# Kernel optimization log

Hardware: AMD Instinct MI355X
Metric: run time of the kernel (lower is better)

The kernel has to match this reference:

```python
import jax
import jax.numpy as jnp
from jax import lax
import numpy as np

D_MODEL = 1024
BATCH = 16
SEQ = 256
DEPTH = 4
DEC_BATCH = 4
DEC_SEQ = 2048
PAST_LEN = 256

GRID_W = 64
N_MIXERS = 3
N_POOL = len(range(0, DEPTH, N_MIXERS))
N_MLA = len(range(1, DEPTH, N_MIXERS))
N_NA = len(range(2, DEPTH, N_MIXERS))

POOL_WINDOWS = (2, 4, 8, 16)
POOL_GROUPS = len(POOL_WINDOWS)
POOL_GROUP_DIM = D_MODEL // POOL_GROUPS

MLA_HEADS = 8
QK_NOPE = 128
QK_ROPE = 64
V_HEAD = 128
Q_LORA = D_MODEL // 2
KV_LORA = D_MODEL // 4
MLA_WIDTH = MLA_HEADS * V_HEAD
MLA_SCALE = (QK_NOPE + QK_ROPE) ** -0.5

NA_HEADS = 16
NA_HEAD_DIM = 64
NA_WIDTH = NA_HEADS * NA_HEAD_DIM
NA_WIN_R = 8
NA_WIN_C = 16
NA_Q_COLS = 16
NA_K_COLS = 2 * NA_WIN_C
NA_SCALE = NA_HEAD_DIM ** -0.5

Q_BLOCK = 128
ROPE_BASE = 10000.0
LN_EPS = 1e-5
RMS_EPS = 1e-6
NEG_INF = -1e30
DEEPNORM_ALPHA = (2 * DEPTH) ** 0.25
DEEPNORM_BETA = (8 * DEPTH) ** -0.25


def layer_norm(x, g, b):
    xf = x.astype(jnp.float32)
    mu = jnp.mean(xf, -1, keepdims=True)
    var = jnp.mean(jnp.square(xf - mu), -1, keepdims=True)
    return ((xf - mu) * lax.rsqrt(var + LN_EPS) * g + b).astype(x.dtype)


def rms_norm(x, g):
    xf = x.astype(jnp.float32)
    return (xf * lax.rsqrt(jnp.mean(xf * xf, -1, keepdims=True) + RMS_EPS) * g).astype(x.dtype)


def adaln(cond, w, b):
    m = jax.nn.silu(cond) @ w + b
    return jnp.split(m[:, None, :], 3, axis=-1)


def axial_rope(x):
    L, dr = x.shape[1], x.shape[-1]
    nf = dr // 4
    inv = ROPE_BASE ** (-jnp.arange(nf, dtype=jnp.float32) / nf)
    t = jnp.arange(L)
    pos = jnp.stack([t // GRID_W, t % GRID_W], -1).astype(jnp.float32)
    ang = pos[:, :, None] * inv
    shape = (1, L) + (1,) * (x.ndim - 3) + (2, nf)
    cos = jnp.cos(ang).reshape(shape)
    sin = jnp.sin(ang).reshape(shape)
    xs = x.astype(jnp.float32).reshape(x.shape[:-1] + (2, 2 * nf))
    x1, x2 = jnp.split(xs, 2, axis=-1)
    out = jnp.concatenate([x1 * cos - x2 * sin, x1 * sin + x2 * cos], -1)
    return out.reshape(x.shape).astype(x.dtype)


def blocked_attention(q, k, v, scale):
    B, Lq, H, dk = q.shape
    nb = Lq // Q_BLOCK
    qb = q.reshape(B, nb, Q_BLOCK, H, dk).transpose(1, 0, 2, 3, 4)

    def one_block(qblk):
        s = jnp.einsum('bqhd,bkhd->bhqk', qblk, k).astype(jnp.float32) * scale
        p = jax.nn.softmax(s, axis=-1)
        return jnp.einsum('bhqk,bkhd->bqhd', p.astype(v.dtype), v)

    o = lax.map(one_block, qb)
    return o.transpose(1, 0, 2, 3, 4).reshape(B, Lq, H, v.shape[-1])


def pool_branch(h, w_in, w_grp, scale, w_out):
    u, z = jnp.split(h @ w_in, 2, axis=-1)
    B, L, _ = u.shape
    ug = u.reshape(B, L, POOL_GROUPS, POOL_GROUP_DIM).astype(jnp.float32)
    csum = jnp.concatenate([jnp.zeros_like(ug[:, :1]), jnp.cumsum(ug, axis=1)], axis=1)
    t = jnp.arange(L)[:, None]
    w = jnp.array(POOL_WINDOWS)[None, :]
    lo = jnp.clip(t - w // 2, 0, L)
    hi = jnp.clip(t + w - w // 2, 0, L)
    gi = jnp.arange(POOL_GROUPS)[None, :]
    win_sum = csum[:, hi, gi] - csum[:, lo, gi]
    cnt = (hi - lo).astype(jnp.float32)[None, :, :, None]
    mixed = (win_sum / cnt - ug).astype(h.dtype)
    mixed = jnp.einsum('blgc,gcd->blgd', mixed, w_grp).reshape(B, L, D_MODEL) * scale
    return (mixed * jax.nn.silu(z)) @ w_out


def mla_inputs(h, w_in, q_norm, w_uq, kv_norm):
    B, L, _ = h.shape
    cq, ckv, kr, z = jnp.split(h @ w_in, [Q_LORA, Q_LORA + KV_LORA, Q_LORA + KV_LORA + QK_ROPE], axis=-1)
    q = (rms_norm(cq, q_norm) @ w_uq).reshape(B, L, MLA_HEADS, QK_NOPE + QK_ROPE)
    return q, rms_norm(ckv, kv_norm), kr, z


def mla_keys_values(ckv, kr, w_ukv):
    B, L, _ = ckv.shape
    kv = (ckv @ w_ukv).reshape(B, L, MLA_HEADS, QK_NOPE + V_HEAD)
    k_nope, v = jnp.split(kv, [QK_NOPE], axis=-1)
    k = jnp.concatenate([k_nope, jnp.broadcast_to(kr[:, :, None, :], (B, L, MLA_HEADS, QK_ROPE))], axis=-1)
    return k, v


def mla_context(h, w_in, q_norm, w_uq, kv_norm, w_ukv, w_out):
    B, L, _ = h.shape
    q, ckv, kr, z = mla_inputs(h, w_in, q_norm, w_uq, kv_norm)
    k, v = mla_keys_values(ckv, kr, w_ukv)
    o = blocked_attention(q, k, v, MLA_SCALE)
    y = (o.reshape(B, L, MLA_WIDTH) * jax.nn.silu(z)) @ w_out
    return y, ckv, kr


def mla_latent(h, ckv_ctx, kr_ctx, w_in, q_norm, w_uq, kv_norm, w_ukv, w_out):
    B, L, _ = h.shape
    q, ckv, kr, z = mla_inputs(h, w_in, q_norm, w_uq, kv_norm)
    q = jnp.concatenate([q[..., :QK_NOPE], axial_rope(q[..., QK_NOPE:])], axis=-1)
    k_ctx, v_ctx = mla_keys_values(ckv_ctx, kr_ctx, w_ukv)
    k_lat, v_lat = mla_keys_values(ckv, axial_rope(kr), w_ukv)
    k = jnp.concatenate([k_ctx, k_lat], axis=1)
    v = jnp.concatenate([v_ctx, v_lat], axis=1)
    o = blocked_attention(q, k, v, MLA_SCALE)
    return (o.reshape(B, L, MLA_WIDTH) * jax.nn.silu(z)) @ w_out


def na_inputs(h, w_in):
    B, L, _ = h.shape
    q, k, v, z = jnp.split(h @ w_in, 4, axis=-1)
    shp = (B, L, NA_HEADS, NA_HEAD_DIM)
    return q.reshape(shp), k.reshape(shp), v.reshape(shp), z


def na_context(h, w_in, w_out):
    B, L, _ = h.shape
    q, k, v, z = na_inputs(h, w_in)
    o = blocked_attention(q, k, v, NA_SCALE)
    y = (o.reshape(B, L, NA_WIDTH) * jax.nn.silu(z)) @ w_out
    return y, k, v


def neighbourhood_attention(q, k, v, k_ctx, v_ctx, rpb):
    B, L, H, dh = q.shape
    rows = L // GRID_W
    kr = min(NA_WIN_R, rows)
    ncb = GRID_W // NA_Q_COLS
    qcols = np.arange(GRID_W).reshape(ncb, NA_Q_COLS)
    cstart = np.clip(qcols - NA_WIN_C // 2, 0, GRID_W - NA_WIN_C)
    bstart = np.clip(np.arange(ncb) * NA_Q_COLS - NA_WIN_C // 2, 0, GRID_W - NA_K_COLS)
    kcols = bstart[:, None] + np.arange(NA_K_COLS)
    col_valid = (kcols[:, None, :] >= cstart[:, :, None]) & (kcols[:, None, :] < cstart[:, :, None] + NA_WIN_C)
    dc_idx = np.clip(kcols[:, None, :] - qcols[:, :, None] + NA_WIN_C - 1, 0, 2 * NA_WIN_C - 2)
    qg = q.reshape(B, rows, GRID_W, H, dh).transpose(1, 0, 2, 3, 4)
    kg = k.reshape(B, rows, GRID_W, H, dh)
    vg = v.reshape(B, rows, GRID_W, H, dh)
    n_loc = kr * NA_K_COLS

    def row_block(args):
        r, q_r = args
        rs = jnp.clip(r - kr // 2, 0, rows - kr)
        kb = lax.dynamic_slice_in_dim(kg, rs, kr, axis=1)[:, :, kcols]
        vb = lax.dynamic_slice_in_dim(vg, rs, kr, axis=1)[:, :, kcols]
        qb = q_r.reshape(B, ncb, NA_Q_COLS, H, dh)
        s_loc = jnp.einsum('bjqhd,bajkhd->bhjqak', qb, kb).astype(jnp.float32) * NA_SCALE
        dr_idx = rs + jnp.arange(kr) - r + NA_WIN_R - 1
        bias = rpb[:, dr_idx[:, None, None, None], dc_idx[None]]
        s_loc = s_loc + bias.transpose(0, 2, 3, 1, 4)[None].astype(jnp.float32)
        s_loc = jnp.where(col_valid[None, None, :, :, None, :], s_loc, NEG_INF)
        s_loc = s_loc.reshape(B, H, ncb, NA_Q_COLS, n_loc)
        s_ctx = jnp.einsum('bjqhd,bchd->bhjqc', qb, k_ctx).astype(jnp.float32) * NA_SCALE
        p = jax.nn.softmax(jnp.concatenate([s_loc, s_ctx], axis=-1), axis=-1).astype(v.dtype)
        p_loc = p[..., :n_loc].reshape(B, H, ncb, NA_Q_COLS, kr, NA_K_COLS)
        o = jnp.einsum('bhjqak,bajkhd->bjqhd', p_loc, vb) + jnp.einsum('bhjqc,bchd->bjqhd', p[..., n_loc:], v_ctx)
        return o.reshape(B, GRID_W, H, dh)

    o = lax.map(row_block, (jnp.arange(rows), qg))
    return o.transpose(1, 0, 2, 3, 4).reshape(B, L, H * dh)


def na_latent(h, k_ctx, v_ctx, w_in, rpb, w_out):
    q, k, v, z = na_inputs(h, w_in)
    o = neighbourhood_attention(q, k, v, k_ctx, v_ctx, rpb)
    return (o * jax.nn.silu(z)) @ w_out


def setup_inputs(seed: int = 0) -> dict:
    key = jax.random.key(seed)
    ks = jax.random.split(key, 25)
    f32 = jnp.float32
    nrm = lambda k, shape, s=1.0: jax.random.normal(k, shape, f32) * s
    D = D_MODEL
    return {
        'x_prompt': nrm(ks[0], (BATCH, SEQ, D)),
        'x_sample': nrm(ks[1], (DEC_BATCH, DEC_SEQ, D)),
        'cache_mla_ckv': nrm(ks[2], (DEC_BATCH, N_MLA, PAST_LEN, KV_LORA)),
        'cache_mla_krope': nrm(ks[3], (DEC_BATCH, N_MLA, PAST_LEN, QK_ROPE)),
        'cache_na_k': nrm(ks[4], (DEC_BATCH, N_NA, PAST_LEN, NA_HEADS, NA_HEAD_DIM)),
        'cache_na_v': nrm(ks[5], (DEC_BATCH, N_NA, PAST_LEN, NA_HEADS, NA_HEAD_DIM)),
        'c': nrm(ks[6], (DEC_BATCH, D)),
        'c_ctx': nrm(ks[7], (D,)),
        'ada_w': nrm(ks[8], (DEPTH, D, 3 * D), 0.5 * D ** -0.5),
        'ada_b': nrm(ks[9], (DEPTH, 3 * D), 0.02),
        'ln_g': 1.0 + nrm(ks[10], (DEPTH, D), 0.02),
        'ln_b': nrm(ks[11], (DEPTH, D), 0.02),
        'pool_w_in': nrm(ks[12], (N_POOL, D, 2 * D), D ** -0.5),
        'pool_w_grp': nrm(ks[13], (N_POOL, POOL_GROUPS, POOL_GROUP_DIM, POOL_GROUP_DIM), POOL_GROUP_DIM ** -0.5),
        'pool_scale': 1.0 + nrm(ks[14], (N_POOL, D), 0.02),
        'pool_w_out': nrm(ks[15], (N_POOL, D, D), DEEPNORM_BETA * D ** -0.5),
        'mla_w_in': nrm(ks[16], (N_MLA, D, Q_LORA + KV_LORA + QK_ROPE + MLA_WIDTH), D ** -0.5),
        'mla_q_norm': 1.0 + nrm(ks[17], (N_MLA, Q_LORA), 0.02),
        'mla_w_uq': nrm(ks[18], (N_MLA, Q_LORA, MLA_HEADS * (QK_NOPE + QK_ROPE)), Q_LORA ** -0.5),
        'mla_kv_norm': 1.0 + nrm(ks[19], (N_MLA, KV_LORA), 0.02),
        'mla_w_ukv': nrm(ks[20], (N_MLA, KV_LORA, MLA_HEADS * (QK_NOPE + V_HEAD)), KV_LORA ** -0.5),
        'mla_w_out': nrm(ks[21], (N_MLA, MLA_WIDTH, D), DEEPNORM_BETA * MLA_WIDTH ** -0.5),
        'na_w_in': nrm(ks[22], (N_NA, D, 4 * NA_WIDTH), D ** -0.5),
        'na_rpb': nrm(ks[23], (N_NA, NA_HEADS, 2 * NA_WIN_R - 1, 2 * NA_WIN_C - 1), 0.1),
        'na_w_out': nrm(ks[24], (N_NA, NA_WIDTH, D), DEEPNORM_BETA * NA_WIDTH ** -0.5),
    }


def reference(x_prompt, x_sample, cache_mla_ckv, cache_mla_krope, cache_na_k, cache_na_v, c, c_ctx,
              ada_w, ada_b, ln_g, ln_b, pool_w_in, pool_w_grp, pool_scale, pool_w_out,
              mla_w_in, mla_q_norm, mla_w_uq, mla_kv_norm, mla_w_ukv, mla_w_out,
              na_w_in, na_rpb, na_w_out):
    yp = x_prompt
    ys = x_sample
# ... rest of the reference not shown
```

## Files before the change

### kernel.hip

```cpp
#include <hip/hip_runtime.h>
#include <hip/hip_cooperative_groups.h>
#include <stdint.h>
#include <string.h>
#include <stdio.h>
namespace cg = cooperative_groups;

#ifndef MULTI_LAUNCH
#define MULTI_LAUNCH 0
#endif

typedef __attribute__((ext_vector_type(8))) short bf16x8;
typedef __attribute__((ext_vector_type(4))) float f32x4;
typedef __attribute__((ext_vector_type(16))) float f32x16;
typedef __attribute__((ext_vector_type(4))) uint32_t u32x4;
typedef unsigned short u16;
#define DI __device__ __forceinline__
#define MFMA32(a, b, c) __builtin_amdgcn_mfma_f32_32x32x16_bf16((a), (b), (c), 0, 0, 0)
#define MFMA16(a, b, c) __builtin_amdgcn_mfma_f32_16x16x32_bf16((a), (b), (c), 0, 0, 0)

constexpr int TC = 4096, TL = 8192, T = 12288;
constexpr int KVR = 4096 + 4 * 2304;
constexpr float LOG2E = 1.4426950408889634f;
constexpr float ALPHA = 1.681792830507429f;
constexpr float MLA_QS = 0.07216878364870323f * LOG2E;
// ... 21 lines not shown
};

DI float bf2f(u16 v) { return __uint_as_float(((uint32_t)v) << 16); }
typedef __attribute__((ext_vector_type(2))) float f32x2;
typedef __attribute__((ext_vector_type(2))) __bf16 bf16x2_t;
DI uint32_t pk2(float a, float b) { f32x2 v = {a, b}; return __builtin_bit_cast(uint32_t, __builtin_convertvector(v, bf16x2_t)); }
DI u16 f2bf(float x) { return (u16)(pk2(x, x) & 0xffffu); }
DI float silu(float v) { return v / (1.f + __expf(-v)); }
DI int cond_of(int t) { return t < TC ? 0 : 1 + ((t - TC) >> 11); }
DI int kvrow_of(int t) { return t < TC ? t : TC + ((t - TC) >> 11) * 2304 + 256 + ((t - TC) & 2047); }
DI int perm16(int key) { const int k = key & 15; return (key & ~15) | (k & 3) | ((k >> 1) & 4) | ((k << 1) & 8); }
DI float wave_sum(float v) {
#pragma unroll
  for (int o = 32; o >= 1; o >>= 1) v += __shfl_xor(v, o);
  return v;
}

#define XB_TMO      128
#define XB_XCNT(j)  (256  + 64 * (j))
#define XB_XSUB(j)  (1280 + 64 * (j))
#define XB_XGEN(j)  (2304 + 64 * (j))
#define XB_TOP      3328
#define XB_TOPGEN   3392
#define XCD_BAR_WORDS 3456
#define XB_SPIN_CAP (1u << 22)
#define LAS __attribute__((address_space(3)))
DI unsigned xb_ld(unsigned* p) { return __hip_atomic_load(p, __ATOMIC_RELAXED, __HIP_MEMORY_SCOPE_AGENT); }
DI unsigned xb_add(unsigned* p, unsigned v) { return __hip_atomic_fetch_add(p, v, __ATOMIC_RELAXED, __HIP_MEMORY_SCOPE_AGENT); }
DI unsigned xb_xcc_id() { return (unsigned)__builtin_amdgcn_s_getreg((3 << 11) | 20) & 0xFu; }
#define XB_SPIN(cond, bar) do { unsigned _sp = 0; while (cond) { __builtin_amdgcn_s_sleep(1); \
    if ((++_sp & 255u) == 0u) { if (xb_ld(&(bar)[XB_TMO])) break; if (_sp > XB_SPIN_CAP) { atomicAdd(&(bar)[XB_TMO], 1u); break; } } } } while (0)
struct XcdBarrier { unsigned* bar; unsigned x; unsigned nloc, nx; };
DI XcdBarrier xcd_barrier_post(unsigned* bar) {
  XcdBarrier b; b.bar = bar; b.x = xb_xcc_id(); b.nloc = 0u; b.nx = 0u;
  if (threadIdx.x == 0) (void)xb_add(&bar[XB_XCNT(b.x)], 1u);
  return b;
}
DI void xcd_barrier_complete(unsigned* bar, unsigned x, unsigned& nloc, unsigned& nx) {
  const unsigned G = gridDim.x * gridDim.y * gridDim.z;
  unsigned sum, cnt, mine, sp = 0u;
  for (;;) {
    sum = 0u; cnt = 0u; mine = 0u;
#pragma unroll
    for (unsigned j = 0; j < 16; ++j) { const unsigned c = xb_ld(&bar[XB_XCNT(j)]); sum += c; cnt += (c > 0u) ? 1u : 0u; mine = (j == x) ? c : mine; }
    if (sum == G) break;
    __builtin_amdgcn_s_sleep(1);
    if ((++sp & 255u) == 0u) { if (xb_ld(&bar[XB_TMO])) break; if (sp > XB_SPIN_CAP) { atomicAdd(&bar[XB_TMO], 1u); break; } }
  }
  nloc = mine > 0u ? mine : 1u; nx = cnt > 0u ? cnt : 1u;
}
DI void xcd_barrier(XcdBarrier& b) {
  asm volatile("s_waitcnt vmcnt(0)" ::: "memory");
  __syncthreads();
  unsigned nloc = b.nloc, nx = b.nx;
  if (threadIdx.x == 0) {
    unsigned* bar = b.bar;
    __builtin_amdgcn_s_waitcnt(0);
    if (nloc == 0u) { xcd_barrier_complete(bar, b.x, nloc, nx); }
    const unsigned old = xb_add(&bar[XB_XSUB(b.x)], 1u);
    const unsigned gen = old / nloc;
    if (old + 1u == (gen + 1u) * nloc) {
      __builtin_amdgcn_fence(__ATOMIC_RELEASE, "agent");
      asm volatile("s_waitcnt vmcnt(0)" ::: "memory");
      const unsigned og = xb_add(&bar[XB_TOP], 1u);
      const unsigned tg = og / nx;
      if (og + 1u == (tg + 1u) * nx) xb_add(&bar[XB_TOPGEN], 1u);
      else XB_SPIN(xb_ld(&bar[XB_TOPGEN]) == tg, bar);
      __builtin_amdgcn_fence(__ATOMIC_ACQUIRE, "agent");
      xb_add(&bar[XB_XGEN(b.x)], 1u);
      asm volatile("s_waitcnt vmcnt(0)" ::: "memory");
    } else {
      XB_SPIN(xb_ld(&bar[XB_XGEN(b.x)]) == gen, bar);
      __builtin_amdgcn_fence(__ATOMIC_ACQUIRE, "agent");
      asm volatile("s_waitcnt vmcnt(0)" ::: "memory");
    }
  }
  if (threadIdx.x < 64) { b.nloc = __builtin_amdgcn_readfirstlane(nloc); b.nx = __builtin_amdgcn_readfirstlane(nx); }
  __syncthreads();
}

template <int MI, class Epi>
DI void gemm_tile(const u16* __restrict__ A, int lda, const u16* __restrict__ Bt, int ldb, int K, int m0, int n0, int nout_off,
                  char* smem, const Epi& epi) {
  constexpr int BM = 64 * MI, ASTG = BM * 128;
  const int tid = threadIdx.x, lane = tid & 63, wid = tid >> 6;
  const int wm = wid >> 1, wn = wid & 1, l31 = lane & 31, lh = lane >> 5;
  char* As = smem;
  char* Bs = smem + 2 * ASTG;
  const int srow = tid >> 3;
  const int scc = ((tid & 7) ^ ((tid >> 4) & 7)) * 8;
  const u16* ag = A + (size_t)(m0 + srow) * lda + scc;
  const u16* bg = Bt + (size_t)(n0 + srow) * ldb + scc;
  LAS char* awr = (LAS char*)(As + wid * 1024);
  LAS char* bwr = (LAS char*)(Bs + wid * 1024);
  f32x16 acc[MI][2];
#pragma unroll
  for (int i = 0; i < MI; i++)
#pragma unroll
    for (int j = 0; j < 2; j++)
#pragma unroll
      for (int r = 0; r < 16; r++) acc[i][j][r] = 0.f;
  __syncthreads();
#pragma unroll
  for (int i = 0; i < 2 * MI; i++)
    __builtin_amdgcn_global_load_lds((const void*)(ag + (size_t)(32 * i) * lda), (LAS void*)(awr + i * 4096), 16, 0, 0);
#pragma unroll
  for (int i = 0; i < 4; i++)
    __builtin_amdgcn_global_load_lds((const void*)(bg + (size_t)(32 * i) * ldb), (LAS void*)(bwr + i * 4096), 16, 0, 0);
  asm volatile("s_waitcnt vmcnt(0)" ::: "memory");
  __syncthreads();
  const int nk = K >> 6;
  const int sw = (l31 >> 1) & 7;
  for (int kt = 0; kt < nk; kt++) {
    const int buf = kt & 1;
    if (kt + 1 < nk) {
#pragma unroll
      for (int i = 0; i < 2 * MI; i++)
        __builtin_amdgcn_global_load_lds((const void*)(ag + (size_t)(32 * i) * lda + (kt + 1) * 64), (LAS void*)(awr + (buf ^ 1) * ASTG + i * 4096), 16, 0, 0);
#pragma unroll
      for (int i = 0; i < 4; i++)
        __builtin_amdgcn_global_load_lds((const void*)(bg + (size_t)(32 * i) * ldb + (kt + 1) * 64), (LAS void*)(bwr + (buf ^ 1) * 16384 + i * 4096), 16, 0, 0);
    }
    const char* as = As + buf * ASTG + (wm * (32 * MI) + l31) * 128;
    const char* bs = Bs + buf * 16384 + (wn * 64 + l31) * 128;
#pragma unroll
    for (int ks = 0; ks < 4; ks++) {
      const int co = ((2 * ks + lh) ^ sw) << 4;
      const bf16x8 b0 = *(const bf16x8*)(bs + co);
      const bf16x8 b1 = *(const bf16x8*)(bs + 32 * 128 + co);
#pragma unroll
      for (int i = 0; i < MI; i++) {
        const bf16x8 a = *(const bf16x8*)(as + i * 32 * 128 + co);
        acc[i][0] = MFMA32(b0, a, acc[i][0]);
        acc[i][1] = MFMA32(b1, a, acc[i][1]);
      }
    }
    asm volatile("s_waitcnt vmcnt(0)" ::: "memory");
    __syncthreads();
  }
#pragma unroll
  for (int i = 0; i < MI; i++)
#pragma unroll
    for (int j = 0; j < 2; j++)
      epi(m0 + wm * (32 * MI) + i * 32 + l31, nout_off + n0 + wn * 64 + j * 32, lh, acc[i][j]);
}

DI void rope_pair(float x1, float x2, int i, float pos, float& o1, float& o2) {
  const float inv = exp2f(-(float)i * (13.287712379549449f / 16.f));
  const float ang = pos * inv;
  const float c = __cosf(ang), s = __sinf(ang);
  o1 = x1 * c - x2 * s;
  o2 = x1 * s + x2 * c;
}

struct EpiPoolG1 {
  u16 *U, *SZ;
  DI void operator()(int m, int nb, int lh, const f32x16& a) const {
#pragma unroll
    for (int g = 0; g < 4; g++) {
      const int n = nb + 8 * g + 4 * lh;
      if (nb < 1024) {
        uint2 v; v.x = pk2(a[4 * g], a[4 * g + 1]); v.y = pk2(a[4 * g + 2], a[4 * g + 3]);
        *(uint2*)(U + (size_t)m * 1024 + n) = v;
      } else {
        uint2 v; v.x = pk2(silu(a[4 * g]), silu(a[4 * g + 1])); v.y = pk2(silu(a[4 * g + 2]), silu(a[4 * g + 3]));
        *(uint2*)(SZ + (size_t)m * 1024 + n - 1024) = v;
      }
    }
  }
};
struct EpiPoolG2 {
  u16* PM; const u16* SZ; const float* scale;
  DI void operator()(int m, int nb, int lh, const f32x16& a) const {
#pragma unroll
    for (int g = 0; g < 4; g++) {
      const int n = nb + 8 * g + 4 * lh;
      const uint2 z = *(const uint2*)(SZ + (size_t)m * 1024 + n);
      const float4 sc = *(const float4*)(scale + n);
      uint2 v;
      v.x = pk2(a[4 * g] * sc.x * bf2f((u16)(z.x & 0xffff)), a[4 * g + 1] * sc.y * bf2f((u16)(z.x >> 16)));
      v.y = pk2(a[4 * g + 2] * sc.z * bf2f((u16)(z.y & 0xffff)), a[4 * g + 3] * sc.w * bf2f((u16)(z.y >> 16)));
      *(uint2*)(PM + (size_t)m * 1024 + n) = v;
    }
  }
};
struct EpiG3 {
  const float *xp, *xs;
  float* out; const float* mod_layer;
  DI void operator()(int m, int nb, int lh, const f32x16& a) const {
    const float* xr = (m < TC) ? xp + (size_t)m * 1024 : xs + (size_t)(m - TC) * 1024;
    const float* gate = mod_layer + cond_of(m) * 3072 + 2048;
#pragma unroll
    for (int g = 0; g < 4; g++) {
      const int n = nb + 8 * g + 4 * lh;
      const float4 x = *(const float4*)(xr + n);
      const float4 gt = *(const float4*)(gate + n);
      float4 r;
      r.x = ALPHA * x.x + gt.x * a[4 * g]; r.y = ALPHA * x.y + gt.y * a[4 * g + 1];
      r.z = ALPHA * x.z + gt.z * a[4 * g + 2]; r.w = ALPHA * x.w + gt.w * a[4 * g + 3];
      *(float4*)(out + (size_t)m * 1024 + n) = r;
    }
  }
};
struct EpiMlaG1 {
  float* RAW; u16* KR; u16* SZ; float* st_kr;
  DI void operator()(int m, int nb, int lh, const f32x16& a) const {
    if (nb >= 1856) return;
    if (nb < 768) {
#pragma unroll
      for (int g = 0; g < 4; g++) {
        const int n = nb + 8 * g + 4 * lh;
        float4 r; r.x = a[4 * g]; r.y = a[4 * g + 1]; r.z = a[4 * g + 2]; r.w = a[4 * g + 3];
        *(float4*)(RAW + (size_t)m * 768 + n) = r;
      }
    } else if (nb < 832) {
      const int off = nb - 768;
      const bool lat = m >= TC;
      const int tt = (m - TC) & 2047;
      const float pos = (off == 0) ? (float)(tt >> 6) : (float)(tt & 63);
      const size_t kr = (size_t)kvrow_of(m) * 64 + off;
#pragma unroll
// ... 322 lines not shown
  const int c = j * 16 + l15;
  const int cstart = min(max(c - 8, 0), 48);
  const u16* kb = p.NK + (size_t)(TC + b * 2304) * 1024 + h * 64;
  const u16* vb = p.NVT + (size_t)16 * 1024 * 256 + (size_t)b * (1024 * 2304) + (size_t)(h * 64) * 2304;
  const float* rp = p.na_rpb + h * 465;
  f32x4 o[4];
#pragma unroll
  for (int d = 0; d < 4; d++) { o[d][0] = 0.f; o[d][1] = 0.f; o[d][2] = 0.f; o[d][3] = 0.f; }
  float m = -1e30f, l = 0.f;
  const int krow0 = 8 * (l15 >> 2) + (l15 & 3);
  for (int cg4 = 0; cg4 < 4; cg4++) {
    bf16x8 kf[4][4];
    bf16x8 vf[4][4];
#pragma unroll
    for (int c4 = 0; c4 < 4; c4++) {
      const int ch = cg4 * 4 + c4;
      const int key0 = ch < 8 ? ch * 32 : 256 + (rs + ch - 8) * 64 + bstart;
      const u16* kp = kb + (size_t)(key0 + krow0) * 1024 + q4 * 8;
      kf[c4][0] = *(const bf16x8*)(kp);
      kf[c4][1] = *(const bf16x8*)(kp + 32);
      kf[c4][2] = *(const bf16x8*)(kp + 4 * 1024);
      kf[c4][3] = *(const bf16x8*)(kp + 4 * 1024 + 32);
#pragma unroll
      for (int d = 0; d < 4; d++) vf[c4][d] = *(const bf16x8*)(vb + (size_t)(d * 16 + l15) * 2304 + key0 + q4 * 8);
    }
#pragma unroll
    for (int c4 = 0; c4 < 4; c4++) {
      const int ch = cg4 * 4 + c4;
      f32x4 s0 = {0.f, 0.f, 0.f, 0.f}, s1 = {0.f, 0.f, 0.f, 0.f};
      s0 = MFMA16(kf[c4][0], qf0, s0);
      s0 = MFMA16(kf[c4][1], qf1, s0);
      s1 = MFMA16(kf[c4][2], qf0, s1);
      s1 = MFMA16(kf[c4][3], qf1, s1);
      if (cg4 >= 2) {
        const int dr = rs + (ch - 8) - r + 7;
#pragma unroll
        for (int i = 0; i < 4; i++) {
          const int kc0 = bstart + q4 * 8 + i, kc1 = kc0 + 4;
          const bool v0 = (kc0 >= cstart) && (kc0 < cstart + 16);
          const bool v1 = (kc1 >= cstart) && (kc1 < cstart + 16);
          const int dc0 = min(max(kc0 - c + 15, 0), 30), dc1 = min(max(kc1 - c + 15, 0), 30);
          const float b0 = rp[dr * 31 + dc0] * LOG2E, b1 = rp[dr * 31 + dc1] * LOG2E;
          s0[i] = v0 ? s0[i] + b0 : -1e30f;
          s1[i] = v1 ? s1[i] + b1 : -1e30f;
        }
      }
      float mx = fmaxf(fmaxf(fmaxf(s0[0], s0[1]), fmaxf(s0[2], s0[3])), fmaxf(fmaxf(s1[0], s1[1]), fmaxf(s1[2], s1[3])));
      mx = fmaxf(mx, __shfl_xor(mx, 16));
      mx = fmaxf(mx, __shfl_xor(mx, 32));
      const float mn = fmaxf(m, mx);
      const float alpha = __builtin_amdgcn_exp2f(m - mn);
      m = mn;
      float ps = 0.f;
#pragma unroll
      for (int i = 0; i < 4; i++) { s0[i] = exp2f(s0[i] - mn); s1[i] = exp2f(s1[i] - mn); ps += s0[i] + s1[i]; }
      l = l * alpha + ps;
      u32x4 pw; pw[0] = pk2(s0[0], s0[1]); pw[1] = pk2(s0[2], s0[3]); pw[2] = pk2(s1[0], s1[1]); pw[3] = pk2(s1[2], s1[3]);
      const bf16x8 pf = __builtin_bit_cast(bf16x8, pw);
#pragma unroll
      for (int d = 0; d < 4; d++) {
        o[d][0] *= alpha; o[d][1] *= alpha; o[d][2] *= alpha; o[d][3] *= alpha;
        o[d] = MFMA16(vf[c4][d], pf, o[d]);
      }
    }
  }
  l += __shfl_xor(l, 16);
  l += __shfl_xor(l, 32);
  const float inv = 1.f / l;
  const u16* szrow = p.SZ + (size_t)t * 1024 + h * 64;
  u16* orow = p.NAO + (size_t)t * 1024 + h * 64;
#pragma unroll
  for (int d = 0; d < 4; d++) {
    const int d0 = d * 16 + q4 * 4;
    const uint2 z = *(const uint2*)(szrow + d0);
    uint2 v;
    v.x = pk2(o[d][0] * inv * bf2f((u16)(z.x & 0xffff)), o[d][1] * inv * bf2f((u16)(z.x >> 16)));
    v.y = pk2(o[d][2] * inv * bf2f((u16)(z.y & 0xffff)), o[d][3] * inv * bf2f((u16)(z.y >> 16)));
    *(uint2*)(orow + d0) = v;
  }
}


DI void attn_na_block(const Params& p, char* smem, int b, int h, int rpair) {
  constexpr int ST = 72;
  const int tid = threadIdx.x, lane = tid & 63, j = tid >> 6, l31 = lane & 31, lh = lane >> 5;
  u16* Kt = (u16*)smem;
  u16* Vt = Kt + 2 * 64 * ST;
  float* bl = (float*)(Vt + 2 * 64 * ST);
  const int r0 = rpair * 2;
  const int qr = r0 + (l31 >> 4), c = j * 16 + (l31 & 15);
  const int t = TC + b * 2048 + qr * 64 + c;
  const int rsq = min(max(qr - 4, 0), 24);
  const int rs0 = min(max(r0 - 4, 0), 24);
  const int nrows = min(max(r0 + 1 - 4, 0), 24) + 8 - rs0;
  const int ntile = 4 + nrows;
  const int bstart = min(max(j * 16 - 8, 0), 32);
  const int cstart = min(max(c - 8, 0), 48);
  const u16* kb = p.NK + (size_t)(TC + b * 2304) * 1024 + h * 64;
  const u16* vb = p.NVT + (size_t)16 * 1024 * 256 + (size_t)b * (1024 * 2304) + (size_t)(h * 64) * 2304;
  const u16* qrow = p.NQ + (size_t)t * 1024 + h * 64;
  bf16x8 qf[4];
#pragma unroll
  for (int s = 0; s < 4; s++) qf[s] = *(const bf16x8*)(qrow + s * 16 + lh * 8);
  f32x16 o[2];
#pragma unroll
  for (int d = 0; d < 2; d++)
#pragma unroll
    for (int r = 0; r < 16; r++) o[d][r] = 0.f;
  float m = -1e30f, l = 0.f;
  const int r16 = l31 & 15;
  const int kap = (l31 & 16) + (r16 & 3) + 4 * ((r16 >> 3) & 1) + 8 * ((r16 >> 2) & 1);
  const int srow = tid >> 3, scc = (tid & 7) * 8;
  u32x4 ra[2], rv[2];
  __syncthreads();
  for (int i = tid; i < 465; i += 256) bl[i] = p.na_rpb[h * 465 + i] * LOG2E;
#pragma unroll
  for (int i = 0; i < 2; i++) {
    ra[i] = *(const u32x4*)(kb + (size_t)(srow + 32 * i) * 1024 + scc);
    rv[i] = *(const u32x4*)(vb + (size_t)(srow + 32 * i) * 2304 + scc);
  }
#pragma unroll
  for (int i = 0; i < 2; i++) {
    *(u32x4*)(Kt + (srow + 32 * i) * ST + scc) = ra[i];
    *(u32x4*)(Vt + (srow + 32 * i) * ST + scc) = rv[i];
  }
  __syncthreads();
  for (int tl = 0; tl < ntile; tl++) {
    const int buf = tl & 1;
    const int tn = (tl + 1 < ntile) ? tl + 1 : tl;
    const int keyn = tn < 4 ? tn * 64 : 256 + (rs0 + tn - 4) * 64;
#pragma unroll
    for (int i = 0; i < 2; i++) {
      ra[i] = *(const u32x4*)(kb + (size_t)(keyn + srow + 32 * i) * 1024 + scc);
      rv[i] = *(const u32x4*)(vb + (size_t)(srow + 32 * i) * 2304 + keyn + scc);
    }
    const u16* Kc = Kt + buf * 64 * ST;
    const u16* Vc = Vt + buf * 64 * ST;
    const bool local = tl >= 4;
    const int gr = rs0 + tl - 4;
    const int nh = local ? 1 : 2;
    for (int hh = 0; hh < nh; hh++) {
      const int koff = local ? bstart : hh * 32;
      f32x16 s0;
#pragma unroll
      for (int r = 0; r < 16; r++) s0[r] = 0.f;
      const u16* kp = Kc + (koff + kap) * ST + lh * 8;
#pragma unroll
      for (int s = 0; s < 4; s++) s0 = MFMA32(*(const bf16x8*)(kp + s * 16), qf[s], s0);
      if (local) {
        const bool rowvalid = (gr >= rsq) && (gr < rsq + 8);
        const int dr = min(max(gr - qr + 7, 0), 14);
#pragma unroll
        for (int i = 0; i < 16; i++) {
          const int kcol = bstart + 16 * (i >> 3) + 8 * lh + (i & 7);
          const bool valid = rowvalid && (kcol >= cstart) && (kcol < cstart + 16);
          const int dc = min(max(kcol - c + 15, 0), 30);
          s0[i] = valid ? s0[i] + bl[dr * 31 + dc] : -1e30f;
        }
      }
      float mx = s0[0];
#pragma unroll
      for (int r = 1; r < 16; r++) mx = fmaxf(mx, s0[r]);
      mx = fmaxf(mx, __shfl_xor(mx, 32));
      if (__any(mx > m + 8.f)) {
        const float mn = fmaxf(m, mx);
        const float alpha = __builtin_amdgcn_exp2f(m - mn);
        m = mn;
        l *= alpha;
#pragma unroll
        for (int d = 0; d < 2; d++)
#pragma unroll
          for (int r = 0; r < 16; r++) o[d][r] *= alpha;
      }
      float ps = 0.f;
#pragma unroll
      for (int r = 0; r < 16; r++) { s0[r] = __builtin_amdgcn_exp2f(s0[r] - m); ps += s0[r]; }
      l += ps;
      const u16* vp = Vc + l31 * ST + koff + lh * 8;
#pragma unroll
      for (int sp = 0; sp < 2; sp++) {
        u32x4 pw;
        pw[0] = pk2(s0[8 * sp + 0], s0[8 * sp + 1]); pw[1] = pk2(s0[8 * sp + 2], s0[8 * sp + 3]);
        pw[2] = pk2(s0[8 * sp + 4], s0[8 * sp + 5]); pw[3] = pk2(s0[8 * sp + 6], s0[8 * sp + 7]);
        const bf16x8 pf = __builtin_bit_cast(bf16x8, pw);
#pragma unroll
        for (int d = 0; d < 2; d++) o[d] = MFMA32(*(const bf16x8*)(vp + d * 32 * ST + sp * 16), pf, o[d]);
      }
    }
    if (tl + 1 < ntile) {
#pragma unroll
      for (int i = 0; i < 2; i++) {
        *(u32x4*)(Kt + (buf ^ 1) * 64 * ST + (srow + 32 * i) * ST + scc) = ra[i];
        *(u32x4*)(Vt + (buf ^ 1) * 64 * ST + (srow + 32 * i) * ST + scc) = rv[i];
      }
    }
    __syncthreads();
  }
  l += __shfl_xor(l, 32);
  const float inv = 1.f / l;
  const u16* szrow = p.SZ + (size_t)t * 1024 + h * 64;
  u16* orow = p.NAO + (size_t)t * 1024 + h * 64;
#pragma unroll
  for (int d = 0; d < 2; d++)
#pragma unroll
    for (int g = 0; g < 4; g++) {
      const int d0 = d * 32 + 8 * g + 4 * lh;
      const uint2 z = *(const uint2*)(szrow + d0);
      uint2 v;
      v.x = pk2(o[d][4 * g] * inv * bf2f((u16)(z.x & 0xffff)), o[d][4 * g + 1] * inv * bf2f((u16)(z.x >> 16)));
      v.y = pk2(o[d][4 * g + 2] * inv * bf2f((u16)(z.y & 0xffff)), o[d][4 * g + 3] * inv * bf2f((u16)(z.y >> 16)));
      *(uint2*)(orow + d0) = v;
    }
}

DI void ph_prep(const Params& p, char* smem) {
  const int tid = threadIdx.x;
  const int ntr = p.nmat_tiles;
  const int ntot = ntr + 192;
  for (int tile = blockIdx.x; tile < ntot; tile += gridDim.x) {
    __syncthreads();
    if (tile < ntr) {
      int mi = 0;
      for (int i = 1; i < 18; i++) if (tile >= p.mats[i].tile0) mi = i;
      const float* src = p.mats[mi].src; u16* dst = p.mats[mi].dst;
      const int K = p.mats[mi].K, Nsrc = p.mats[mi].Nsrc, Ndst = p.mats[mi].Ndst;
      const int lt = tile - p.mats[mi].tile0;
      const int ntn = Ndst >> 6;
      const int kt = lt / ntn, nt = lt - kt * ntn;
      float* ts = (float*)smem;
#pragma unroll
      for (int i = 0; i < 4; i++) {
        const int k = i * 16 + (tid >> 4), n4 = (tid & 15) * 4, n = nt * 64 + n4;
        float4 v = {0.f, 0.f, 0.f, 0.f};
        if (n < Nsrc) v = *(const float4*)(src + (size_t)(kt * 64 + k) * Nsrc + n);
        ts[k * 65 + n4] = v.x; ts[k * 65 + n4 + 1] = v.y; ts[k * 65 + n4 + 2] = v.z; ts[k * 65 + n4 + 3] = v.w;
      }
      __syncthreads();
      const int n = tid >> 2, kc = (tid & 3) * 16;
      uint32_t w[8];
#pragma unroll
      for (int e = 0; e < 8; e++) w[e] = pk2(ts[(kc + 2 * e) * 65 + n], ts[(kc + 2 * e + 1) * 65 + n]);
      u16* dp = dst + (size_t)(nt * 64 + n) * K + kt * 64 + kc;
      uint4 v0; v0.x = w[0]; v0.y = w[1]; v0.z = w[2]; v0.w = w[3];
      uint4 v1; v1.x = w[4]; v1.y = w[5]; v1.z = w[6]; v1.w = w[7];
      *(uint4*)dp = v0; *(uint4*)(dp + 8) = v1;
    } else {
      const int at = tile - ntr;
      const int layer = at / 48, c0 = (at - layer * 48) * 64;
      float* sc = (float*)smem;
      float* red = sc + 5 * 1024;
      for (int i = tid; i < 5 * 1024; i += 256) {
        const int n = i >> 10, k = i & 1023;
        const float v = (n == 0) ? p.c_ctx[k] : p.c[(n - 1) * 1024 + k];
        sc[i] = silu(v);
      }
      __syncthreads();
      const int c4 = (tid & 15) * 4, kg = tid >> 4;
      float acc[5][4];
#pragma unroll
      for (int n = 0; n < 5; n++) { acc[n][0] = 0.f; acc[n][1] = 0.f; acc[n][2] = 0.f; acc[n][3] = 0.f; }
      const float* w = p.ada_w + (size_t)layer * 1024 * 3072 + c0 + c4;
#pragma unroll 4
      for (int kk = 0; kk < 64; kk++) {
        const int k = kg * 64 + kk;
        const float4 wv = *(const float4*)(w + (size_t)k * 3072);
#pragma unroll
        for (int n = 0; n < 5; n++) {
          const float s = sc[n * 1024 + k];
          acc[n][0] += s * wv.x; acc[n][1] += s * wv.y; acc[n][2] += s * wv.z; acc[n][3] += s * wv.w;
        }
      }
#pragma unroll
      for (int n = 0; n < 5; n++) {
        float4 r; r.x = acc[n][0]; r.y = acc[n][1]; r.z = acc[n][2]; r.w = acc[n][3];
        *(float4*)(red + (kg * 5 + n) * 64 + c4) = r;
      }
      __syncthreads();
      for (int o = tid; o < 320; o += 256) {
        const int n = o >> 6, cc = o & 63;
        float s = 0.f;
#pragma unroll
        for (int g = 0; g < 16; g++) s += red[(g * 5 + n) * 64 + cc];
        s += p.ada_b[layer * 3072 + c0 + cc];
        p.mod[(layer * 5 + n) * 3072 + c0 + cc] = s;
      }
    }
  }
}

DI void ph_h0(const Params& p) {
  for (int idx = blockIdx.x * 256 + threadIdx.x; idx < T * 128; idx += gridDim.x * 256) {
    const int t = idx >> 7, c0 = (idx & 127) * 8;
    const float* xr = (t < TC) ? p.x_prompt + (size_t)t * 1024 : p.x_sample + (size_t)(t - TC) * 1024;
    const float* md = p.mod + cond_of(t) * 3072;
    const float4 x0 = *(const float4*)(xr + c0), x1 = *(const float4*)(xr + c0 + 4);
    const float4 sh0 = *(const float4*)(md + c0), sh1 = *(const float4*)(md + c0 + 4);
    const float4 sc0 = *(const float4*)(md + 1024 + c0), sc1 = *(const float4*)(md + 1024 + c0 + 4);
    uint4 v;
    v.x = pk2(x0.x * (1.f + sc0.x) + sh0.x, x0.y * (1.f + sc0.y) + sh0.y);
    v.y = pk2(x0.z * (1.f + sc0.z) + sh0.z, x0.w * (1.f + sc0.w) + sh0.w);
    v.z = pk2(x1.x * (1.f + sc1.x) + sh1.x, x1.y * (1.f + sc1.y) + sh1.y);
    v.w = pk2(x1.z * (1.f + sc1.z) + sh1.z, x1.w * (1.f + sc1.w) + sh1.w);
    *(uint4*)(p.H + (size_t)t * 1024 + c0) = v;
  }
}

template <class Epi>
DI void gemm_phase(const u16* A, int lda, const u16* Bt, int ldb, int K, int MT, int NT, char* smem, const Epi& epi) {
  const int ntile = MT * NT;
  for (int tile = blockIdx.x; tile < ntile; tile += gridDim.x) {
    const int nt = tile / MT, mt = tile - nt * MT;
    gemm_tile<3>(A, lda, Bt, ldb, K, mt * 192, nt * 128, 0, smem, epi);
  }
}

DI void unpack8(const u32x4& u, float* f) {
  f[0] = __uint_as_float(u[0] << 16); f[1] = __uint_as_float(u[0] & 0xffff0000u);
  f[2] = __uint_as_float(u[1] << 16); f[3] = __uint_as_float(u[1] & 0xffff0000u);
  f[4] = __uint_as_float(u[2] << 16); f[5] = __uint_as_float(u[2] & 0xffff0000u);
  f[6] = __uint_as_float(u[3] << 16); f[7] = __uint_as_float(u[3] & 0xffff0000u);
}
template <int HW>
DI void mix_item(const Params& p, int rpair) {
  const int lane = threadIdx.x & 63;
  constexpr int g = (HW == 1) ? 0 : (HW == 2) ? 1 : (HW == 4) ? 2 : 3;
  constexpr int NR = 8 + 2 * HW;
  const int c0 = (g * 32 + (lane & 31)) * 8;
  const int t0 = (rpair * 2 + (lane >> 5)) * 8;
  int s0, L, tt0;
  if (t0 < TC) { s0 = t0 & ~255; tt0 = t0 & 255; L = 256; } else { s0 = TC + ((t0 - TC) & ~2047); tt0 = (t0 - TC) & 2047; L = 2048; }
// ... 355 lines not shown
```

Before: 1.177 ms.

## Deepen GEMM and neighbourhood-attention load pipelines with async LDS loads

The GEMM tile now prefetches two K-steps ahead with global_load_lds. It waits with partial vmcnt counts and loads all fragments into registers before issuing the MFMAs, so the buffer can be refilled while math runs. The neighbourhood-attention block moves from register-staged double buffering to a 4-stage direct-to-LDS pipeline with swizzled rows. It also precomputes a padded bias table and column masks, which removes per-element clamping and select logic. In the prep phase, the adaLN tiles are now scheduled before the weight-transpose tiles. The trade-offs are more LDS use, more registers for the hoisted fragments, and correctness that relies on exact vmcnt counts.

```diff
diff --git a/kernel.hip b/kernel.hip
--- a/kernel.hip
+++ b/kernel.hip
@@ -127,7 +127,7 @@
 template <int MI, class Epi>
 DI void gemm_tile(const u16* __restrict__ A, int lda, const u16* __restrict__ Bt, int ldb, int K, int m0, int n0, int nout_off,
                   char* smem, const Epi& epi) {
-  constexpr int BM = 64 * MI, ASTG = BM * 128;
+  constexpr int BM = 64 * MI, ASTG = BM * 128, NG = 2 * MI + 4;
   const int tid = threadIdx.x, lane = tid & 63, wid = tid >> 6;
   const int wm = wid >> 1, wn = wid & 1, l31 = lane & 31, lh = lane >> 5;
   char* As = smem;
@@ -145,43 +145,51 @@
     for (int j = 0; j < 2; j++)
 #pragma unroll
       for (int r = 0; r < 16; r++) acc[i][j][r] = 0.f;
+  const int nk = K >> 6;
   __syncthreads();
 #pragma unroll
-  for (int i = 0; i < 2 * MI; i++)
-    __builtin_amdgcn_global_load_lds((const void*)(ag + (size_t)(32 * i) * lda), (LAS void*)(awr + i * 4096), 16, 0, 0);
-#pragma unroll
-  for (int i = 0; i < 4; i++)
-    __builtin_amdgcn_global_load_lds((const void*)(bg + (size_t)(32 * i) * ldb), (LAS void*)(bwr + i * 4096), 16, 0, 0);
-  asm volatile("s_waitcnt vmcnt(0)" ::: "memory");
-  __syncthreads();
-  const int nk = K >> 6;
+  for (int t = 0; t < 2; t++) {
+#pragma unroll
+    for (int i = 0; i < 2 * MI; i++)
+      __builtin_amdgcn_global_load_lds((const void*)(ag + (size_t)(32 * i) * lda + t * 64), (LAS void*)(awr + t * ASTG + i * 4096), 16, 0, 0);
+#pragma unroll
+    for (int i = 0; i < 4; i++)
+      __builtin_amdgcn_global_load_lds((const void*)(bg + (size_t)(32 * i) * ldb + t * 64), (LAS void*)(bwr + t * 16384 + i * 4096), 16, 0, 0);
+  }
   const int sw = (l31 >> 1) & 7;
   for (int kt = 0; kt < nk; kt++) {
     const int buf = kt & 1;
-    if (kt + 1 < nk) {
-#pragma unroll
-      for (int i = 0; i < 2 * MI; i++)
-        __builtin_amdgcn_global_load_lds((const void*)(ag + (size_t)(32 * i) * lda + (kt + 1) * 64), (LAS void*)(awr + (buf ^ 1) * ASTG + i * 4096), 16, 0, 0);
-#pragma unroll
-      for (int i = 0; i < 4; i++)
-        __builtin_amdgcn_global_load_lds((const void*)(bg + (size_t)(32 * i) * ldb + (kt + 1) * 64), (LAS void*)(bwr + (buf ^ 1) * 16384 + i * 4096), 16, 0, 0);
-    }
+    if (kt + 1 < nk) asm volatile("s_waitcnt vmcnt(%0)" :: "n"(NG) : "memory");
+    else asm volatile("s_waitcnt vmcnt(0)" ::: "memory");
+    __builtin_amdgcn_s_barrier();
     const char* as = As + buf * ASTG + (wm * (32 * MI) + l31) * 128;
     const char* bs = Bs + buf * 16384 + (wn * 64 + l31) * 128;
+    bf16x8 fa[4][MI], fb[4][2];
 #pragma unroll
     for (int ks = 0; ks < 4; ks++) {
       const int co = ((2 * ks + lh) ^ sw) << 4;
-      const bf16x8 b0 = *(const bf16x8*)(bs + co);
-      const bf16x8 b1 = *(const bf16x8*)(bs + 32 * 128 + co);
+      fb[ks][0] = *(const bf16x8*)(bs + co);
+      fb[ks][1] = *(const bf16x8*)(bs + 32 * 128 + co);
+#pragma unroll
+      for (int i = 0; i < MI; i++) fa[ks][i] = *(const bf16x8*)(as + i * 32 * 128 + co);
+    }
+    asm volatile("s_waitcnt lgkmcnt(0)" ::: "memory");
+    __builtin_amdgcn_s_barrier();
+    if (kt + 2 < nk) {
+#pragma unroll
+      for (int i = 0; i < 2 * MI; i++)
+        __builtin_amdgcn_global_load_lds((const void*)(ag + (size_t)(32 * i) * lda + (kt + 2) * 64), (LAS void*)(awr + buf * ASTG + i * 4096), 16, 0, 0);
+#pragma unroll
+      for (int i = 0; i < 4; i++)
+        __builtin_amdgcn_global_load_lds((const void*)(bg + (size_t)(32 * i) * ldb + (kt + 2) * 64), (LAS void*)(bwr + buf * 16384 + i * 4096), 16, 0, 0);
+    }
+#pragma unroll
+    for (int ks = 0; ks < 4; ks++)
 #pragma unroll
       for (int i = 0; i < MI; i++) {
-        const bf16x8 a = *(const bf16x8*)(as + i * 32 * 128 + co);
-        acc[i][0] = MFMA32(b0, a, acc[i][0]);
-        acc[i][1] = MFMA32(b1, a, acc[i][1]);
-      }
-    }
-    asm volatile("s_waitcnt vmcnt(0)" ::: "memory");
-    __syncthreads();
+        acc[i][0] = MFMA32(fb[ks][0], fa[ks][i], acc[i][0]);
+        acc[i][1] = MFMA32(fb[ks][1], fa[ks][i], acc[i][1]);
+      }
   }
 #pragma unroll
   for (int i = 0; i < MI; i++)
@@ -670,11 +678,8 @@
 
 
 DI void attn_na_block(const Params& p, char* smem, int b, int h, int rpair) {
-  constexpr int ST = 72;
   const int tid = threadIdx.x, lane = tid & 63, j = tid >> 6, l31 = lane & 31, lh = lane >> 5;
-  u16* Kt = (u16*)smem;
-  u16* Vt = Kt + 2 * 64 * ST;
-  float* bl = (float*)(Vt + 2 * 64 * ST);
+  float* bl = (float*)(smem + 65536);
   const int r0 = rpair * 2;
   const int qr = r0 + (l31 >> 4), c = j * 16 + (l31 & 15);
   const int t = TC + b * 2048 + qr * 64 + c;
@@ -698,32 +703,48 @@
   float m = -1e30f, l = 0.f;
   const int r16 = l31 & 15;
   const int kap = (l31 & 16) + (r16 & 3) + 4 * ((r16 >> 3) & 1) + 8 * ((r16 >> 2) & 1);
-  const int srow = tid >> 3, scc = (tid & 7) * 8;
-  u32x4 ra[2], rv[2];
+  const int srow = tid >> 3, scc = ((tid & 7) ^ ((tid >> 4) & 7)) * 8;
+  const u16* ksrc = kb + (size_t)srow * 1024 + scc;
+  const u16* vsrc = vb + (size_t)srow * 2304 + scc;
+  LAS char* wbase = (LAS char*)(smem + (tid >> 6) * 1024);
+  const int swV = (l31 >> 1) & 7;
   __syncthreads();
-  for (int i = tid; i < 465; i += 256) bl[i] = p.na_rpb[h * 465 + i] * LOG2E;
-#pragma unroll
-  for (int i = 0; i < 2; i++) {
-    ra[i] = *(const u32x4*)(kb + (size_t)(srow + 32 * i) * 1024 + scc);
-    rv[i] = *(const u32x4*)(vb + (size_t)(srow + 32 * i) * 2304 + scc);
-  }
-#pragma unroll
-  for (int i = 0; i < 2; i++) {
-    *(u32x4*)(Kt + (srow + 32 * i) * ST + scc) = ra[i];
-    *(u32x4*)(Vt + (srow + 32 * i) * ST + scc) = rv[i];
-  }
-  __syncthreads();
+  for (int idx = tid; idx < 1024; idx += 256) {
+    const int dr = idx >> 6, off = (idx & 63) - 16;
+    const float v = p.na_rpb[h * 465 + min(dr, 14) * 31 + min(max(off, 0), 30)] * LOG2E;
+    bl[idx] = (dr == 15) ? -1e30f : ((off >= 0 && off < 31) ? v : 0.f);
+  }
+  float am[16];
+#pragma unroll
+  for (int i = 0; i < 16; i++) {
+    const int kcol = bstart + 16 * (i >> 3) + 8 * lh + (i & 7);
+    am[i] = ((kcol >= cstart) && (kcol < cstart + 16)) ? 0.f : -1e30f;
+  }
+  const int ab = 16 + bstart + 8 * lh - c + 15;
+#pragma unroll
+  for (int tl = 0; tl < 3; tl++) {
+    const int key0 = tl * 64;
+    LAS char* wb = wbase + tl * 16384;
+    __builtin_amdgcn_global_load_lds((const void*)(ksrc + (size_t)key0 * 1024), (LAS void*)(wb), 16, 0, 0);
+    __builtin_amdgcn_global_load_lds((const void*)(ksrc + (size_t)(key0 + 32) * 1024), (LAS void*)(wb + 4096), 16, 0, 0);
+    __builtin_amdgcn_global_load_lds((const void*)(vsrc + key0), (LAS void*)(wb + 8192), 16, 0, 0);
+    __builtin_amdgcn_global_load_lds((const void*)(vsrc + (size_t)32 * 2304 + key0), (LAS void*)(wb + 8192 + 4096), 16, 0, 0);
+  }
+  asm volatile("s_waitcnt vmcnt(8)" ::: "memory");
+  asm volatile("s_waitcnt lgkmcnt(0)" ::: "memory");
+  __builtin_amdgcn_s_barrier();
   for (int tl = 0; tl < ntile; tl++) {
-    const int buf = tl & 1;
-    const int tn = (tl + 1 < ntile) ? tl + 1 : tl;
-    const int keyn = tn < 4 ? tn * 64 : 256 + (rs0 + tn - 4) * 64;
-#pragma unroll
-    for (int i = 0; i < 2; i++) {
-      ra[i] = *(const u32x4*)(kb + (size_t)(keyn + srow + 32 * i) * 1024 + scc);
-      rv[i] = *(const u32x4*)(vb + (size_t)(srow + 32 * i) * 2304 + keyn + scc);
-    }
-    const u16* Kc = Kt + buf * 64 * ST;
-    const u16* Vc = Vt + buf * 64 * ST;
+    if (tl + 3 < ntile) {
+      const int tn = tl + 3;
+      const int key0 = tn < 4 ? tn * 64 : 256 + (rs0 + tn - 4) * 64;
+      LAS char* wb = wbase + (tn & 3) * 16384;
+      __builtin_amdgcn_global_load_lds((const void*)(ksrc + (size_t)key0 * 1024), (LAS void*)(wb), 16, 0, 0);
+      __builtin_amdgcn_global_load_lds((const void*)(ksrc + (size_t)(key0 + 32) * 1024), (LAS void*)(wb + 4096), 16, 0, 0);
+      __builtin_amdgcn_global_load_lds((const void*)(vsrc + key0), (LAS void*)(wb + 8192), 16, 0, 0);
+      __builtin_amdgcn_global_load_lds((const void*)(vsrc + (size_t)32 * 2304 + key0), (LAS void*)(wb + 8192 + 4096), 16, 0, 0);
+    }
+    const char* Kc = smem + (tl & 3) * 16384;
+    const char* Vc = Kc + 8192;
     const bool local = tl >= 4;
     const int gr = rs0 + tl - 4;
     const int nh = local ? 1 : 2;
@@ -732,19 +753,17 @@
       f32x16 s0;
 #pragma unroll
       for (int r = 0; r < 16; r++) s0[r] = 0.f;
-      const u16* kp = Kc + (koff + kap) * ST + lh * 8;
-#pragma unroll
-      for (int s = 0; s < 4; s++) s0 = MFMA32(*(const bf16x8*)(kp + s * 16), qf[s], s0);
+      const int krow = koff + kap;
+      const char* kp = Kc + krow * 128;
+      const int swK = (krow >> 1) & 7;
+#pragma unroll
+      for (int s = 0; s < 4; s++) s0 = MFMA32(*(const bf16x8*)(kp + (((2 * s + lh) ^ swK) << 4)), qf[s], s0);
       if (local) {
         const bool rowvalid = (gr >= rsq) && (gr < rsq + 8);
-        const int dr = min(max(gr - qr + 7, 0), 14);
-#pragma unroll
-        for (int i = 0; i < 16; i++) {
-          const int kcol = bstart + 16 * (i >> 3) + 8 * lh + (i & 7);
-          const bool valid = rowvalid && (kcol >= cstart) && (kcol < cstart + 16);
-          const int dc = min(max(kcol - c + 15, 0), 30);
-          s0[i] = valid ? s0[i] + bl[dr * 31 + dc] : -1e30f;
-        }
+        const int dr = rowvalid ? min(max(gr - qr + 7, 0), 14) : 15;
+        const float* bp = bl + dr * 64 + ab;
+#pragma unroll
+        for (int i = 0; i < 16; i++) s0[i] += bp[16 * (i >> 3) + (i & 7)] + am[i];
       }
       float mx = s0[0];
 #pragma unroll
@@ -764,25 +783,24 @@
 #pragma unroll
       for (int r = 0; r < 16; r++) { s0[r] = __builtin_amdgcn_exp2f(s0[r] - m); ps += s0[r]; }
       l += ps;
-      const u16* vp = Vc + l31 * ST + koff + lh * 8;
+      const char* vp = Vc + l31 * 128;
+      const int vch = (koff >> 3) + lh;
 #pragma unroll
       for (int sp = 0; sp < 2; sp++) {
         u32x4 pw;
         pw[0] = pk2(s0[8 * sp + 0], s0[8 * sp + 1]); pw[1] = pk2(s0[8 * sp + 2], s0[8 * sp + 3]);
         pw[2] = pk2(s0[8 * sp + 4], s0[8 * sp + 5]); pw[3] = pk2(s0[8 * sp + 6], s0[8 * sp + 7]);
         const bf16x8 pf = __builtin_bit_cast(bf16x8, pw);
-#pragma unroll
-        for (int d = 0; d < 2; d++) o[d] = MFMA32(*(const bf16x8*)(vp + d * 32 * ST + sp * 16), pf, o[d]);
-      }
-    }
-    if (tl + 1 < ntile) {
-#pragma unroll
-      for (int i = 0; i < 2; i++) {
-        *(u32x4*)(Kt + (buf ^ 1) * 64 * ST + (srow + 32 * i) * ST + scc) = ra[i];
-        *(u32x4*)(Vt + (buf ^ 1) * 64 * ST + (srow + 32 * i) * ST + scc) = rv[i];
-      }
-    }
-    __syncthreads();
+        const int vo = ((vch + 2 * sp) ^ swV) << 4;
+#pragma unroll
+        for (int d = 0; d < 2; d++) o[d] = MFMA32(*(const bf16x8*)(vp + d * 32 * 128 + vo), pf, o[d]);
+      }
+    }
+    if (tl + 3 < ntile) asm volatile("s_waitcnt vmcnt(8)" ::: "memory");
+    else if (tl + 2 < ntile) asm volatile("s_waitcnt vmcnt(4)" ::: "memory");
+    else asm volatile("s_waitcnt vmcnt(0)" ::: "memory");
+    asm volatile("s_waitcnt lgkmcnt(0)" ::: "memory");
+    __builtin_amdgcn_s_barrier();
   }
   l += __shfl_xor(l, 32);
   const float inv = 1.f / l;
@@ -807,12 +825,13 @@
   const int ntot = ntr + 192;
   for (int tile = blockIdx.x; tile < ntot; tile += gridDim.x) {
     __syncthreads();
-    if (tile < ntr) {
+    if (tile >= 192) {
+      const int ttile = tile - 192;
       int mi = 0;
-      for (int i = 1; i < 18; i++) if (tile >= p.mats[i].tile0) mi = i;
+      for (int i = 1; i < 18; i++) if (ttile >= p.mats[i].tile0) mi = i;
       const float* src = p.mats[mi].src; u16* dst = p.mats[mi].dst;
       const int K = p.mats[mi].K, Nsrc = p.mats[mi].Nsrc, Ndst = p.mats[mi].Ndst;
-      const int lt = tile - p.mats[mi].tile0;
+      const int lt = ttile - p.mats[mi].tile0;
       const int ntn = Ndst >> 6;
       const int kt = lt / ntn, nt = lt - kt * ntn;
       float* ts = (float*)smem;
@@ -833,7 +852,7 @@
       uint4 v1; v1.x = w[4]; v1.y = w[5]; v1.z = w[6]; v1.w = w[7];
       *(uint4*)dp = v0; *(uint4*)(dp + 8) = v1;
     } else {
-      const int at = tile - ntr;
+      const int at = tile;
       const int layer = at / 48, c0 = (at - layer * 48) * 64;
       float* sc = (float*)smem;
       float* red = sc + 5 * 1024;
```

Result: no change. 1.158 ms (-1.7%).
